# Performance work log

Hardware: AMD Instinct MI355X
Metric: run time of the kernel (lower is better)

Reference implementation:

```python
"""One inference step of a chunk-causal hybrid streaming encoder (1 layer), two request groups, shared weights.

Layer (sandwich norm + adaLN conditioning, parallel head groups):
  shift/scale/gate (x2) = silu(c) @ w_ada + b_ada
  h = RMSNorm_pre(x) * (1 + scale1) + shift1
  u = h @ w_in  -> columns [diff q | diff k | diff v | sb q | sb k | sb v]
  mix = concat(differential attention (4 heads, ALiBi, chunk mask), stick-breaking attention (8 heads, strictly causal))
  x = x + gate1 * RMSNorm_post(mix @ w_out)
  x = x + gate2 * RMSNorm_post(relu(h2 @ w_up)^2 @ w_down),  h2 = RMSNorm_pre(x) * (1 + scale2) + shift2

Inputs: x_prompt (BATCH, SEQ, D_MODEL), x_sample (DEC_BATCH, DEC_SEQ, D_MODEL),
  c_prompt (BATCH, D_MODEL), c_sample (DEC_BATCH, D_MODEL),
  cache_diff_k, cache_diff_v (DEPTH, DEC_BATCH, PAST_LEN, DIFF_HEADS, 2*HEAD_DIM),
  cache_sb_k, cache_sb_v (DEPTH, DEC_BATCH, PAST_LEN, SB_HEADS, HEAD_DIM), then weights.
Output tuple:
  (y_prompt (BATCH, SEQ, D_MODEL), y_sample (DEC_BATCH, DEC_SEQ, D_MODEL),
   diff_k_prompt, diff_v_prompt (DEPTH, BATCH, SEQ, DIFF_HEADS, 2*HEAD_DIM),
   sb_k_prompt, sb_v_prompt (DEPTH, BATCH, SEQ, SB_HEADS, HEAD_DIM),
   diff_k_sample, diff_v_sample (DEPTH, DEC_BATCH, DEC_SEQ, DIFF_HEADS, 2*HEAD_DIM),
   sb_k_sample, sb_v_sample (DEPTH, DEC_BATCH, DEC_SEQ, SB_HEADS, HEAD_DIM))
"""
import math
import jax, jax.numpy as jnp
from jax import lax
import numpy as np

D_MODEL = 1024
BATCH = 8
SEQ = 2048
DEPTH = 1
DEC_BATCH = 16
DEC_SEQ = 64
PAST_LEN = 2048

CHUNK = 64
Q_BLOCK = 128
HEAD_DIM = 64
DIFF_HEADS = 4
SB_HEADS = 8
DIFF_WIDTH = DIFF_HEADS * 2 * HEAD_DIM
SB_WIDTH = SB_HEADS * HEAD_DIM
MIX_WIDTH = DIFF_WIDTH + SB_WIDTH
IN_WIDTH = 3 * MIX_WIDTH
D_FF = 4 * D_MODEL
EPS = 1e-6
NEG = -1e30


def rmsnorm(x, g):
    xf = x.astype(jnp.float32)
    y = xf * lax.rsqrt(jnp.mean(xf * xf, axis=-1, keepdims=True) + EPS)
    return (y * g.astype(jnp.float32)).astype(x.dtype)


def alibi_slopes():
    return jnp.asarray(2.0 ** (-8.0 * np.arange(1, DIFF_HEADS + 1) / DIFF_HEADS), dtype=jnp.float32)


def lambda_init(layer):
    return 0.8 - 0.6 * math.exp(-0.3 * layer)


def modulate(c, w_ada, b_ada):
    m = jax.nn.silu(c) @ w_ada + b_ada
    return jnp.split(m[:, None, :], 6, axis=-1)


def split_proj(u):
    b, t, _ = u.shape
    cuts = [DIFF_WIDTH, 2 * DIFF_WIDTH, 3 * DIFF_WIDTH, 3 * DIFF_WIDTH + SB_WIDTH, 3 * DIFF_WIDTH + 2 * SB_WIDTH]
    qd, kd, vd, qs, ks, vs = jnp.split(u, cuts, axis=-1)
    qd = qd.reshape(b, t, DIFF_HEADS, 2, HEAD_DIM)
    kd = kd.reshape(b, t, DIFF_HEADS, 2 * HEAD_DIM)
    vd = vd.reshape(b, t, DIFF_HEADS, 2 * HEAD_DIM)
    qs = qs.reshape(b, t, SB_HEADS, HEAD_DIM)
    ks = ks.reshape(b, t, SB_HEADS, HEAD_DIM)
    vs = vs.reshape(b, t, SB_HEADS, HEAD_DIM)
    return qd, kd, vd, qs, ks, vs


def mix_queries(qd, qs, q_pos, kd, vd, ks, vs, k_pos, lam, subln_g, lam_init):
    '''Both head groups for a block of queries against all given keys.
    qd (B,Tq,Hd,2,d), qs (B,Tq,Hs,d), kd/vd (B,Tk,Hd,2d), ks/vs (B,Tk,Hs,d). Returns (B,Tq,MIX_WIDTH) f32.'''
    f32 = jnp.float32
    b, tk = kd.shape[0], kd.shape[1]
    tq = qd.shape[1]
    scale = HEAD_DIM ** -0.5
    kd2 = kd.reshape(b, tk, DIFF_HEADS, 2, HEAD_DIM)
    s = jnp.einsum('bqhmd,bkhmd->bhmqk', qd.astype(f32), kd2.astype(f32)) * scale
    dist = jnp.abs(q_pos[:, None] - k_pos[None, :]).astype(f32)
    s = s - alibi_slopes()[None, :, None, None, None] * dist
    visible = (k_pos[None, :] // CHUNK) <= (q_pos[:, None] // CHUNK)
    p = jax.nn.softmax(jnp.where(visible, s, NEG), axis=-1)
    a = p[:, :, 0] - lam * p[:, :, 1]
    od = jnp.einsum('bhqk,bkhe->bqhe', a, vd.astype(f32))
    od = rmsnorm(od, subln_g) * (1.0 - lam_init)
    z = jnp.einsum('bqhd,bkhd->bhqk', qs.astype(f32), ks.astype(f32)) * scale
    earlier = k_pos[None, :] < q_pos[:, None]
    log_keep = jnp.where(earlier, jax.nn.log_sigmoid(-z), 0.0)
    between = lax.cumsum(log_keep, axis=3, reverse=True) - log_keep
    w = jnp.where(earlier, jnp.exp(jax.nn.log_sigmoid(z) + between), 0.0)
    osb = jnp.einsum('bhqk,bkhd->bqhd', w, vs.astype(f32))
    return jnp.concatenate([od.reshape(b, tq, DIFF_WIDTH), osb.reshape(b, tq, SB_WIDTH)], axis=-1)


def prompt_mix(qd, kd, vd, qs, ks, vs, lam, subln_g, lam_init):
    b, s = qd.shape[0], qd.shape[1]
    nblk = s // Q_BLOCK
    k_pos = jnp.arange(s)
    qd_blocks = qd.reshape(b, nblk, Q_BLOCK, DIFF_HEADS, 2, HEAD_DIM).swapaxes(0, 1)
    qs_blocks = qs.reshape(b, nblk, Q_BLOCK, SB_HEADS, HEAD_DIM).swapaxes(0, 1)

    def blk(args):
        i, qd_b, qs_b = args
        q_pos = i * Q_BLOCK + jnp.arange(Q_BLOCK)
        return mix_queries(qd_b, qs_b, q_pos, kd, vd, ks, vs, k_pos, lam, subln_g, lam_init)

    out = lax.map(blk, (jnp.arange(nblk), qd_blocks, qs_blocks))
    return out.swapaxes(0, 1).reshape(b, s, MIX_WIDTH)


def sample_mix(qd, kd, vd, qs, ks, vs, ck_d, cv_d, ck_s, cv_s, lam, subln_g, lam_init):
    past, t = ck_d.shape[1], qd.shape[1]
    q_pos = past + jnp.arange(t)
    k_pos = jnp.arange(past + t)
    kd_all = jnp.concatenate([ck_d.astype(kd.dtype), kd], axis=1)
    vd_all = jnp.concatenate([cv_d.astype(vd.dtype), vd], axis=1)
    ks_all = jnp.concatenate([ck_s.astype(ks.dtype), ks], axis=1)
    vs_all = jnp.concatenate([cv_s.astype(vs.dtype), vs], axis=1)
    return mix_queries(qd, qs, q_pos, kd_all, vd_all, ks_all, vs_all, k_pos, lam, subln_g, lam_init)


def pre(x, g, shift, scale):
    return rmsnorm(x, g) * (1.0 + scale) + shift


def post_add(x, y, g, gate):
    return x + gate * rmsnorm(y, g)


def ffn(h, w_up, w_down):
    return jnp.square(jax.nn.relu(h @ w_up)) @ w_down


def setup_inputs(seed: int = 0) -> dict:
    key = jax.random.key(seed)
    ks = jax.random.split(key, 24)
    f32 = jnp.float32
    nrm = lambda k, shape, s: jax.random.normal(k, shape, f32) * s
    gain = lambda k, shape: 1.0 + 0.1 * jax.random.normal(k, shape, f32)
    return {
        'x_prompt': nrm(ks[0], (BATCH, SEQ, D_MODEL), 1.0),
        'x_sample': nrm(ks[1], (DEC_BATCH, DEC_SEQ, D_MODEL), 1.0),
        'c_prompt': nrm(ks[2], (BATCH, D_MODEL), 1.0),
        'c_sample': nrm(ks[3], (DEC_BATCH, D_MODEL), 1.0),
        'cache_diff_k': nrm(ks[4], (DEPTH, DEC_BATCH, PAST_LEN, DIFF_HEADS, 2 * HEAD_DIM), 1.0),
        'cache_diff_v': nrm(ks[5], (DEPTH, DEC_BATCH, PAST_LEN, DIFF_HEADS, 2 * HEAD_DIM), 1.0),
        'cache_sb_k': nrm(ks[6], (DEPTH, DEC_BATCH, PAST_LEN, SB_HEADS, HEAD_DIM), 1.0),
        'cache_sb_v': nrm(ks[7], (DEPTH, DEC_BATCH, PAST_LEN, SB_HEADS, HEAD_DIM), 1.0),
        'w_ada': nrm(ks[8], (DEPTH, D_MODEL, 6 * D_MODEL), 0.2 * D_MODEL ** -0.5),
        'b_ada': nrm(ks[9], (DEPTH, 6 * D_MODEL), 0.02),
        'g_pre_mix': gain(ks[10], (DEPTH, D_MODEL)),
        'g_post_mix': gain(ks[11], (DEPTH, D_MODEL)),
        'w_in': nrm(ks[12], (DEPTH, D_MODEL, IN_WIDTH), D_MODEL ** -0.5),
        'lambda_q1': nrm(ks[13], (DEPTH, HEAD_DIM), 0.1),
        'lambda_k1': nrm(ks[14], (DEPTH, HEAD_DIM), 0.1),
        'lambda_q2': nrm(ks[15], (DEPTH, HEAD_DIM), 0.1),
        'lambda_k2': nrm(ks[16], (DEPTH, HEAD_DIM), 0.1),
        'diff_subln_g': gain(ks[17], (DEPTH, 2 * HEAD_DIM)),
        'w_out': nrm(ks[18], (DEPTH, MIX_WIDTH, D_MODEL), MIX_WIDTH ** -0.5),
        'g_pre_ffn': gain(ks[19], (DEPTH, D_MODEL)),
        'g_post_ffn': gain(ks[20], (DEPTH, D_MODEL)),
        'w_up': nrm(ks[21], (DEPTH, D_MODEL, D_FF), D_MODEL ** -0.5),
        'w_down': nrm(ks[22], (DEPTH, D_FF, D_MODEL), D_FF ** -0.5),
    }


def reference(x_prompt, x_sample, c_prompt, c_sample, cache_diff_k, cache_diff_v, cache_sb_k, cache_sb_v,
              w_ada, b_ada, g_pre_mix, g_post_mix, w_in, lambda_q1, lambda_k1, lambda_q2, lambda_k2,
              diff_subln_g, w_out, g_pre_ffn, g_post_ffn, w_up, w_down):
    hp, hs = x_prompt, x_sample
    dkp, dvp, skp, svp, dks, dvs, sks, svs = [], [], [], [], [], [], [], []
    for l in range(DEPTH):
        lam_init = lambda_init(l)
        f32 = jnp.float32
        lam = (jnp.exp(jnp.sum(lambda_q1[l].astype(f32) * lambda_k1[l].astype(f32)))
               - jnp.exp(jnp.sum(lambda_q2[l].astype(f32) * lambda_k2[l].astype(f32))) + lam_init)
        sh1p, sc1p, ga1p, sh2p, sc2p, ga2p = modulate(c_prompt, w_ada[l], b_ada[l])
        sh1s, sc1s, ga1s, sh2s, sc2s, ga2s = modulate(c_sample, w_ada[l], b_ada[l])
        qd, kd, vd, qs, ks_, vs = split_proj(pre(hp, g_pre_mix[l], sh1p, sc1p) @ w_in[l])
        mix_p = prompt_mix(qd, kd, vd, qs, ks_, vs, lam, diff_subln_g[l], lam_init).astype(hp.dtype)
        hp = post_add(hp, mix_p @ w_out[l], g_post_mix[l], ga1p)
        hp = post_add(hp, ffn(pre(hp, g_pre_ffn[l], sh2p, sc2p), w_up[l], w_down[l]), g_post_ffn[l], ga2p)
        dkp.append(kd); dvp.append(vd); skp.append(ks_); svp.append(vs)
        qd, kd, vd, qs, ks_, vs = split_proj(pre(hs, g_pre_mix[l], sh1s, sc1s) @ w_in[l])
        mix_s = sample_mix(qd, kd, vd, qs, ks_, vs, cache_diff_k[l], cache_diff_v[l], cache_sb_k[l], cache_sb_v[l],
                           lam, diff_subln_g[l], lam_init).astype(hs.dtype)
        hs = post_add(hs, mix_s @ w_out[l], g_post_mix[l], ga1s)
        hs = post_add(hs, ffn(pre(hs, g_pre_ffn[l], sh2s, sc2s), w_up[l], w_down[l]), g_post_ffn[l], ga2s)
        dks.append(kd); dvs.append(vd); sks.append(ks_); svs.append(vs)
    diff_k_prompt = jnp.stack(dkp)
    diff_v_prompt = jnp.stack(dvp)
    sb_k_prompt = jnp.stack(skp)
    sb_v_prompt = jnp.stack(svp)
    diff_k_sample = jnp.stack(dks)
    diff_v_sample = jnp.stack(dvs)
    sb_k_sample = jnp.stack(sks)
    sb_v_sample = jnp.stack(svs)
    return (hp, hs, diff_k_prompt, diff_v_prompt, sb_k_prompt, sb_v_prompt,
            diff_k_sample, diff_v_sample, sb_k_sample, sb_v_sample)
```

## Files before the change

### kernel.hip

```cpp
#include <hip/hip_runtime.h>
#include <hip/hip_cooperative_groups.h>
#include <cstdio>
#include <cstdint>
namespace cg = cooperative_groups;
namespace pg8 {
#define PG8_LAS __attribute__((address_space(3)))
typedef unsigned short bf16_t;
typedef short bf16x8 __attribute__((ext_vector_type(8)));
typedef float f32x4 __attribute__((ext_vector_type(4)));
typedef unsigned u32x4 __attribute__((ext_vector_type(4)));
constexpr int BM = 256, BK = 64, HALF = 128, HTB = HALF * BK * 2  , STAGE_BYTES = 8 * HTB, NXCD = 8, WGM = 8;

__host__ __device__ __forceinline__ int lds_byte(int r, int c) { const int st = (r >> 4) * 2 + (c >> 5), rr = r & 15, cc = c & 31, ob = rr * 64 + cc * 2; return st * 1024 + (ob ^ (((ob >> 9) & 1) << 5)); }
__host__ __device__ __forceinline__ void stage_rc(int b, int& R, int& C) { const int st = b / 1024, sb = b % 1024, swz = sb ^ (((sb >> 9) & 1) << 5); R = (st >> 1) * 16 + swz / 64; C = (st & 1) * 32 + (swz % 64) / 2; }
__host__ __device__ __forceinline__ int perm32(int rho) { const int n = rho >> 4, i = rho & 15; return 8 * (i >> 2) + 4 * n + (i & 3); }

struct Unit { int pm, pn, k0, kn, ks; };
struct Gemm { const bf16_t* A; const bf16_t* Bt; int M, N, K; };

struct StaticOrder {
    int nM, nN, nwg, G, c, kt;
    __host__ __device__ void init(int M, int N, int G_, int c_, int K_) { nM = M / BM; nN = N / BM; nwg = nM * nN; G = G_; c = c_; kt = K_ / BK; }
    __host__ __device__ bool next(int i, Unit& u) const {
        const long L = (long)i * G + c; if (L >= nwg) return false;
// ... 28 lines not shown
    const f32x2 s = (v * v) * (-0.72134752044f);
    f32x2 e; e.x = __builtin_amdgcn_exp2f(s.x); e.y = __builtin_amdgcn_exp2f(s.y);
    const f32x2 m = v * (q * e), r = v - m;
    f32x2 o; o.x = v.x < 0.f ? m.x : r.x; o.y = v.y < 0.f ? m.y : r.y; return o;
}

template <int ACT  > struct EpiBf16 {
    static constexpr bool PERM = true, AFTER_DRAIN = false; static_assert(ACT == 0 || ACT == 1, "EpiBf16: ACT is 0 (none) or 1 (gelu_pk)");
    bf16_t* O; int ldc; const float* bias; int split_cols; size_t split_stride; float scale0;
    __device__ __forceinline__ void operator()(const f32x4 (&acc)[2][2][4][2], const Unit& u, int wr, int wc, int fr, int fq) const {
        const int row0 = u.pm * BM + wr * 64 + fr; int colt = u.pn * BM; bf16_t* base = O;
        float sc = 1.f; if (split_cols) { const int t = colt / split_cols; base += (size_t)t * split_stride; colt -= t * split_cols; if (t == 0) sc = scale0; }
        const int col0 = colt + wc * 32 + 8 * fq, bcol0 = u.pn * BM + wc * 32 + 8 * fq;
        f32x4 bv[2][2];
#pragma unroll
        for (int bj = 0; bj < 2; ++bj)
#pragma unroll
            for (int n = 0; n < 2; ++n) bv[bj][n] = bias ? *(const f32x4*)(bias + bcol0 + bj * HALF + 4 * n) : (f32x4){0.f, 0.f, 0.f, 0.f};
#pragma unroll
        for (int ai = 0; ai < 2; ++ai)
#pragma unroll
            for (int m = 0; m < 4; ++m) { bf16_t* rowp = base + (size_t)(row0 + ai * HALF + m * 16) * ldc + col0;
#pragma unroll
                for (int bj = 0; bj < 2; ++bj) { f32x4 v0 = acc[ai][bj][m][0] + bv[bj][0], v1 = acc[ai][bj][m][1] + bv[bj][1];
                    if (ACT == 1) { f32x2 a = gelu_pk((f32x2){v0[0], v0[1]}), b = gelu_pk((f32x2){v0[2], v0[3]}), c = gelu_pk((f32x2){v1[0], v1[1]}), d = gelu_pk((f32x2){v1[2], v1[3]});
                        v0 = (f32x4){a.x, a.y, b.x, b.y}; v1 = (f32x4){c.x, c.y, d.x, d.y}; }
                    v0 = v0 * sc; v1 = v1 * sc; u32x4 w; w.x = cvt_pk_bf16(v0[0], v0[1]); w.y = cvt_pk_bf16(v0[2], v0[3]); w.z = cvt_pk_bf16(v1[0], v1[1]); w.w = cvt_pk_bf16(v1[2], v1[3]);
                    *(u32x4*)(rowp + bj * HALF) = w; } }
    }
};

template <class Epi, class Sched, bool ALIGN_EPI = false, bool SP2 = false>
__device__ __forceinline__ void gemm_phase(PG8_LAS unsigned char* lds, const Gemm g, const Sched& S, const Epi& E) {
    const int tid = threadIdx.x, wid = __builtin_amdgcn_readfirstlane(tid >> 6), lane = tid & 63, wr = wid >> 2, wc = wid & 3, fr = lane & 15, fq = lane >> 4;
    const int K = g.K;
    unsigned voffA[2], voffB[2];
#pragma unroll
    for (int i = 0; i < 2; ++i) { int R, C; stage_rc(tid * 16 + i * 8192, R, C); const int Rb = Epi::PERM ? ((R & ~31) + perm32(R & 31)) : R;
        voffA[i] = (unsigned)(R * K + C) * 2u; voffB[i] = (unsigned)(Rb * K + C) * 2u; }
    const size_t kstep = (size_t)(BK * 2);
    const size_t hstep = (size_t)HALF * K * 2;
    const size_t tstep = 2 * hstep;
    const unsigned ldsw = (unsigned)wid * 1024u;
    const int aoff = lds_byte(wr * 64 + fr, fq * 8), boff = lds_byte(wc * 32 + fr, fq * 8);
#define PG8_SA(b, h) (((b) * 2 + (h)) * HTB)
#define PG8_SB(b, h) ((4 + (b) * 2 + (h)) * HTB)
#define PG8_STAGE(bufoff, gbase, voff) do { _Pragma("unroll") for (int _i = 0; _i < 2; ++_i) \
        __builtin_amdgcn_global_load_lds((const unsigned*)((const char*)(gbase) + (voff)[_i]), (PG8_LAS unsigned*)(lds + (bufoff) + ldsw + _i * 8192), 16, 0, 0); } while (0)
#define PG8_LDA(dst, b, h) do { _Pragma("unroll") for (int m = 0; m < 4; ++m) _Pragma("unroll") for (int k = 0; k < 2; ++k) dst[m][k] = *(const PG8_LAS bf16x8*)(lds + PG8_SA(b, h) + aoff + m * 2048 + k * 1024); } while (0)
#define PG8_LDB(dst, b, h) do { _Pragma("unroll") for (int n = 0; n < 2; ++n) _Pragma("unroll") for (int k = 0; k < 2; ++k) dst[n][k] = *(const PG8_LAS bf16x8*)(lds + PG8_SB(b, h) + boff + n * 2048 + k * 1024); } while (0)
#define PG8_MMA(ai, bj, At, Bt) do { __builtin_amdgcn_s_setprio(1); _Pragma("unroll") for (int m = 0; m < 4; ++m) _Pragma("unroll") for (int n = 0; n < 2; ++n) _Pragma("unroll") for (int k = 0; k < 2; ++k) \
        acc[ai][bj][m][n] = __builtin_amdgcn_mfma_f32_16x16x32_bf16(Bt[n][k], At[m][k], acc[ai][bj][m][n], 0, 0, 0); __builtin_amdgcn_s_setprio(0); } while (0)
#define PG8_WAIT_V(n) asm volatile("s_waitcnt vmcnt(" #n ")" ::: "memory")
#define PG8_WAIT_L(n) asm volatile("s_waitcnt lgkmcnt(" #n ")" ::: "memory")
#define PG8_BAR __builtin_amdgcn_s_barrier()
#define PG8_SCHED __builtin_amdgcn_sched_barrier(0)
    Unit cur, nxt; int ui = 0;
    if (!S.next(0, cur)) return;
    f32x4 acc[2][2][4][2];
#pragma unroll
    for (int a = 0; a < 2; ++a)
#pragma unroll
        for (int b = 0; b < 2; ++b)
#pragma unroll
            for (int m = 0; m < 4; ++m)
#pragma unroll
                for (int n = 0; n < 2; ++n) acc[a][b][m][n] = (f32x4){0.f, 0.f, 0.f, 0.f};
// ... 275 lines not shown
    const f32x4* gp = (const f32x4*)gpost + lane; const f32x4* ga = (const f32x4*)(mb + 2 * DM) + lane;
    float s2 = 0.f; f32x4* orow = (f32x4*)outrow + lane;
#pragma unroll
    for (int j = 0; j < 4; ++j) { x1[j] = xr[64 * j] + ga[64 * j] * (y[j] * r1 * gp[64 * j]); orow[64 * j] = x1[j];
        s2 += (x1[j].x * x1[j].x + x1[j].y * x1[j].y) + (x1[j].z * x1[j].z + x1[j].w * x1[j].w); }
    const float r2 = rsqrtf(wave_sum(s2) * (1.f / DM) + EPS);
    const f32x4* g2 = (const f32x4*)gpre2 + lane; const f32x4* sh = (const f32x4*)(mb + 3 * DM) + lane; const f32x4* sc = (const f32x4*)(mb + 4 * DM) + lane;
    u32x2* o8 = (u32x2*)xnrow + lane;
#pragma unroll
    for (int j = 0; j < 4; ++j) { const f32x4 h = x1[j] * r2 * g2[64 * j] * (sc[64 * j] + 1.f) + sh[64 * j]; u32x2 w; w.x = cvtpk(h.x, h.y); w.y = cvtpk(h.z, h.w); o8[64 * j] = w; }
}
DI void p8_row(const void* yrow, int nsum, const float* mod, const float* gpost, float* outrow, int bi, int lane) {
    f32x4 y[4]; float s = 0.f;
#pragma unroll
    for (int j = 0; j < 4; ++j) { y[j] = load_y(yrow, nsum, lane, j);
        s += (y[j].x * y[j].x + y[j].y * y[j].y) + (y[j].z * y[j].z + y[j].w * y[j].w); }
    const float r1 = rsqrtf(wave_sum(s) * (1.f / DM) + EPS);
    const f32x4* gp = (const f32x4*)gpost + lane; const f32x4* ga = (const f32x4*)(mod + (size_t)bi * NMOD + 5 * DM) + lane; f32x4* orow = (f32x4*)outrow + lane;
#pragma unroll
    for (int j = 0; j < 4; ++j) orow[64 * j] = orow[64 * j] + ga[64 * j] * (y[j] * r1 * gp[64 * j]);
}

namespace att {
#define MFMA32(a, b, c) __builtin_amdgcn_mfma_f32_32x32x16_bf16((a), (b), (c), 0, 0, 0)
typedef short v4i16_t __attribute__((ext_vector_type(4)));
DI unsigned off_b(unsigned row, unsigned ch) { return 256u * row + 16u * (ch ^ (((row & 3u) << 2) | ((row >> 2) & 3u))); }
DI s16x4 trr(const LAS char* p) { return __builtin_bit_cast(s16x4, __builtin_amdgcn_ds_read_tr16_b64_v4i16((LAS v4i16_t*)p)); }
DI bf16x8 cat8(s16x4 lo, s16x4 hi) { return (bf16x8){lo[0], lo[1], lo[2], lo[3], hi[0], hi[1], hi[2], hi[3]}; }
template <int S> DI bf16x8 pack8(const f32x16& x) { u32x4 p; p[0] = cvtpk(x[8 * S], x[8 * S + 1]); p[1] = cvtpk(x[8 * S + 2], x[8 * S + 3]); p[2] = cvtpk(x[8 * S + 4], x[8 * S + 5]); p[3] = cvtpk(x[8 * S + 6], x[8 * S + 7]); return __builtin_bit_cast(bf16x8, p); }
DI u32x4 cvt8(u32x4 a, u32x4 b) {
    u32x4 o; o.x = cvtpk(__uint_as_float(a.x), __uint_as_float(a.y)); o.y = cvtpk(__uint_as_float(a.z), __uint_as_float(a.w));
    o.z = cvtpk(__uint_as_float(b.x), __uint_as_float(b.y)); o.w = cvtpk(__uint_as_float(b.z), __uint_as_float(b.w)); return o; }

struct Ctx {
    const bf16_t* U; bf16_t* MIX;
    const float *cdk, *cdv, *csk, *csv;
    const float* subg; float lam;
};

DI void diff_unit(const Ctx& C, LAS char* lds, bool sample, int b, int hh, int u) {
    int tid_ = threadIdx.x; asm volatile("" : "+v"(tid_));
    const int tid = tid_, lane = tid & 63, r = lane & 31, h = lane >> 5, w = __builtin_amdgcn_readfirstlane(tid >> 6);
    const int qblk = w >> 1, map = w & 1;
    const bool active = sample ? (w < 4) : true;
    const int ncache = sample ? 32 : 0;
    const int tokbase = sample ? MP + b * DSEQ : b * SEQ;
    const int cbase = b * PAST;
    const int Tmax = sample ? 32 : 2 * u + 1;
    const int qrel = sample ? 32 * qblk : 128 * u + 32 * qblk;
    const int Tw = sample ? 32 : (qrel >> 6);
    const int qpos = (sample ? PAST : 0) + qrel + r;
    const int qrow = tokbase + (active ? qrel : 0) + r;
    bf16x8 qf[4];
#pragma unroll
    for (int ds = 0; ds < 4; ++ds) qf[ds] = *(const bf16x8*)(C.U + (size_t)qrow * NIN + hh * 128 + map * 64 + 16 * ds + 8 * h);
    unsigned kaddr[4];
    { const unsigned x = ((r & 3u) << 2) | ((r >> 2) & 3u);
#pragma unroll
      for (int ds = 0; ds < 4; ++ds) kaddr[ds] = 256u * r + 16u * ((unsigned)(2 * (4 * map + ds) + h) ^ x); }
    unsigned vaddr[2][4];
    { const unsigned blk = (lane >> 4) & 1, q = (lane & 15) >> 2, p = lane & 3;
#pragma unroll
      for (int t = 0; t < 2; ++t)
#pragma unroll
          for (int c = 0; c < 4; ++c) vaddr[t][c] = off_b(8 * t + 4 * h + q, 4 * c + 2 * blk + (p >> 1)) + 8 * (p & 1); }
    const int srow = tid >> 4, sch = tid & 15;
    const unsigned sdst0 = off_b(srow, sch), sdst1 = off_b(srow + 32, sch);
    u32x4 st[4];
    auto issue_bf = [&](int t) {
        const bf16_t* g0 = C.U + (size_t)(tokbase + 64 * (t - ncache) + srow) * NIN + hh * 128 + sch * 8 + 512; const bf16_t* g1 = g0 + (size_t)32 * NIN;
        st[0] = *(const u32x4*)g0; st[1] = *(const u32x4*)g1; st[2] = *(const u32x4*)(g0 + 512); st[3] = *(const u32x4*)(g1 + 512);
    };
    auto commit_bf = [&](int buf) {
        LAS char* kimg = lds + buf * 32768; LAS char* vimg = kimg + 16384;
        *(LAS u32x4*)(kimg + sdst0) = st[0]; *(LAS u32x4*)(kimg + sdst1) = st[1]; *(LAS u32x4*)(vimg + sdst0) = st[2]; *(LAS u32x4*)(vimg + sdst1) = st[3];
    };
    auto issue_f32 = [&](int t, int isv) {
        const float* src = isv ? C.cdv : C.cdk;
        const size_t o0 = (size_t)(cbase + 64 * t + srow) * 512 + hh * 128 + sch * 8, o1 = o0 + (size_t)32 * 512;
        st[0] = *(const u32x4*)(src + o0); st[1] = *(const u32x4*)(src + o0 + 4); st[2] = *(const u32x4*)(src + o1); st[3] = *(const u32x4*)(src + o1 + 4);
    };
    auto commit_f32 = [&](int buf, int isv) {
        LAS char* img = lds + buf * 32768 + (isv ? 16384 : 0);
        *(LAS u32x4*)(img + sdst0) = cvt8(st[0], st[1]); *(LAS u32x4*)(img + sdst1) = cvt8(st[2], st[3]);
    };
    const float slope = __builtin_amdgcn_exp2f(-2.f * (float)(hh + 1));
    const float sl2 = slope * LOG2E;
    f32x16 o[4];
#pragma unroll
    for (int dt = 0; dt < 4; ++dt)
#pragma unroll
        for (int i = 0; i < 16; ++i) o[dt][i] = 0.f;
    float mrun = 0.f, lrun = 0.f;

    if (Tmax < ncache) { issue_f32(Tmax, 0); commit_f32(0, 0); issue_f32(Tmax, 1); commit_f32(0, 1); } else { issue_bf(Tmax); commit_bf(0); }
    __syncthreads();
    int cur = 0;
    for (int t = Tmax; t >= 0; --t) {
        const bool comp = active && t <= Tw;
        const bool nf32 = (t - 1) < ncache;
        const LAS char* kimg = lds + cur * 32768; const LAS char* vimg = kimg + 16384;
        bf16x8 P[4];
        if (t > 0) { if (nf32) issue_f32(t - 1, 0); else issue_bf(t - 1); }
        if (comp) {
            const bool diag = (t == Tw);
            f32x16 s0, s1;
            const float kb0 = sl2 * (float)(64 * t + 4 * h) - mrun;
            if (!diag) {
#pragma unroll
                for (int i = 0; i < 16; ++i) { const float ci = (float)((i & 3) + 8 * (i >> 2)); s0[i] = __builtin_fmaf(sl2, ci, kb0); s1[i] = __builtin_fmaf(sl2, ci + 32.f, kb0); }
            } else {
                float dq = (float)(qpos - 64 * t - 4 * h); asm volatile("" : "+v"(dq));
                const float m2 = -2.f * sl2;
#pragma unroll
                for (int i = 0; i < 16; ++i) { const float ci = (float)((i & 3) + 8 * (i >> 2));
                    s0[i] = __builtin_fmaf(m2, fmaxf(ci - dq, 0.f), __builtin_fmaf(sl2, ci, kb0)); s1[i] = __builtin_fmaf(m2, fmaxf(ci + 32.f - dq, 0.f), __builtin_fmaf(sl2, ci + 32.f, kb0)); }
            }
#pragma unroll
            for (int ds = 0; ds < 4; ++ds) {
                const bf16x8 k0 = *(const LAS bf16x8*)(kimg + kaddr[ds]); const bf16x8 k1 = *(const LAS bf16x8*)(kimg + kaddr[ds] + 8192);
                s0 = MFMA32(k0, qf[ds], s0); s1 = MFMA32(k1, qf[ds], s1); }
            float mx = fmaxf(s0[0], s1[0]);
#pragma unroll
            for (int i = 1; i < 16; ++i) mx = fmaxf(mx, fmaxf(s0[i], s1[i]));
            mx = xswap_max(mx);
            if (diag || __any(mx > 0.f)) {
                const float dl = diag ? mx : fmaxf(mx, 0.f), alpha = diag ? 0.f : __builtin_amdgcn_exp2f(-dl); mrun += dl; lrun *= alpha;
#pragma unroll
                for (int i = 0; i < 16; ++i) { s0[i] -= dl; s1[i] -= dl; }
#pragma unroll
                for (int dt = 0; dt < 4; ++dt)
#pragma unroll
                    for (int i = 0; i < 16; ++i) o[dt][i] *= alpha; }
            float ps = 0.f;
#pragma unroll
            for (int i = 0; i < 16; ++i) { s0[i] = __builtin_amdgcn_exp2f(s0[i]); s1[i] = __builtin_amdgcn_exp2f(s1[i]); ps += s0[i] + s1[i]; }
            lrun += ps;
            P[0] = pack8<0>(s0); P[1] = pack8<1>(s0); P[2] = pack8<0>(s1); P[3] = pack8<1>(s1);
        }
        if (t > 0 && nf32) { commit_f32(cur ^ 1, 0); issue_f32(t - 1, 1); }
        if (comp) {
#pragma unroll
            for (int dt = 0; dt < 4; ++dt)
#pragma unroll
                for (int ks = 0; ks < 4; ++ks) { const s16x4 lo = trr(vimg + vaddr[0][dt] + 4096 * ks), hi = trr(vimg + vaddr[1][dt] + 4096 * ks);
                    o[dt] = MFMA32(cat8(lo, hi), P[ks], o[dt]); }
        }
        if (t > 0) { if (nf32) commit_f32(cur ^ 1, 1); else commit_bf(cur ^ 1); }
        __syncthreads();
        cur ^= 1;
    }
    const float inv = 1.f / xswap_add(lrun);
    LAS float* X = (LAS float*)(lds + (w >> 1) * 16384);
    if (active && map == 1) { const float f = C.lam * inv;
#pragma unroll
        for (int dt = 0; dt < 4; ++dt)
#pragma unroll
            for (int i = 0; i < 16; ++i) X[(dt * 16 + i) * 64 + lane] = o[dt][i] * f; }
    __syncthreads();
    if (active && map == 0) { float ss = 0.f;
#pragma unroll
        for (int dt = 0; dt < 4; ++dt)
#pragma unroll
            for (int i = 0; i < 16; ++i) { const float v = o[dt][i] * inv - X[(dt * 16 + i) * 64 + lane]; o[dt][i] = v; ss += v * v; }
        ss = xswap_add(ss);
        const float rn = rsqrtf(ss * (1.f / 128.f) + EPS) * 0.8f;
        bf16_t* orow = C.MIX + (size_t)qrow * DM + hh * 128;
#pragma unroll
        for (int dt = 0; dt < 4; ++dt)
#pragma unroll
            for (int g = 0; g < 4; ++g) { const int d = 32 * dt + 8 * g + 4 * h; const f32x4 gg = *(const f32x4*)(C.subg + d);
                u32x2 wv; wv.x = cvtpk(o[dt][4 * g] * rn * gg.x, o[dt][4 * g + 1] * rn * gg.y); wv.y = cvtpk(o[dt][4 * g + 2] * rn * gg.z, o[dt][4 * g + 3] * rn * gg.w);
                *(u32x2*)(orow + d) = wv; } }
    __syncthreads();
}

constexpr float SB_THR = -150.f;
DI void sb_unit(const Ctx& C, LAS char* lds, bool sample, int b, int hh, int qb) {
    int tid_ = threadIdx.x; asm volatile("" : "+v"(tid_));
    const int tid = tid_, lane = tid & 63, r = lane & 31, h = lane >> 5, w = __builtin_amdgcn_readfirstlane(tid >> 6);
    const bool active = sample ? (w < 2) : true;
    const int ncache = sample ? 32 : 0;
    const int tokbase = sample ? MP + b * DSEQ : b * SEQ;
    const int cbase = b * PAST;
    const int Tmax = sample ? 32 : 4 * qb + 3;
    const int qrel = sample ? 32 * w : 256 * qb + 32 * w;
    const int Tw = sample ? 32 : (qrel >> 6);
    const int qi = (qrel & 63) + r;
    const int qrow = tokbase + (active ? qrel : 0) + r;
    LAS unsigned* flags = (LAS unsigned*)(lds + 32768);
    bf16x8 qf[4];
#pragma unroll
    for (int ds = 0; ds < 4; ++ds) qf[ds] = *(const bf16x8*)(C.U + (size_t)qrow * NIN + 1536 + hh * 64 + 16 * ds + 8 * h);
    unsigned kaddr[4];
    { const unsigned x = ((r & 3u) << 2) | ((r >> 2) & 3u);
#pragma unroll
      for (int ds = 0; ds < 4; ++ds) kaddr[ds] = 256u * r + 16u * ((unsigned)(2 * ds + h) ^ x); }
    unsigned vaddr[2][2];
    { const unsigned blk = (lane >> 4) & 1, q = (lane & 15) >> 2, p = lane & 3;
#pragma unroll
      for (int t = 0; t < 2; ++t)
#pragma unroll
          for (int c = 0; c < 2; ++c) vaddr[t][c] = off_b(8 * t + 4 * h + q, 4 * (c + 2) + 2 * blk + (p >> 1)) + 8 * (p & 1); }
    bf16x8 tri[2];
#pragma unroll
    for (int s = 0; s < 2; ++s)
#pragma unroll
        for (int j = 0; j < 8; ++j) tri[s][j] = ((16 * s + 8 * (j >> 2) + 4 * h + (j & 3)) > r) ? (short)0x3F80 : (short)0;
    const int srow = tid >> 4, sch = tid & 15;
    const unsigned sdst0 = off_b(srow, sch), sdst1 = off_b(srow + 32, sch);
    const int scol = (sch < 8) ? (2048 + hh * 64 + sch * 8) : (2560 + hh * 64 + (sch - 8) * 8);
    const float* csrc = (sch < 8) ? C.csk : C.csv;
    u32x4 st[4];
    auto issue = [&](int t) {
        if (t < ncache) {
            const size_t o0 = (size_t)(cbase + 64 * t + srow) * 512 + hh * 64 + (sch & 7) * 8, o1 = o0 + (size_t)32 * 512;
            st[0] = *(const u32x4*)(csrc + o0); st[1] = *(const u32x4*)(csrc + o0 + 4); st[2] = *(const u32x4*)(csrc + o1); st[3] = *(const u32x4*)(csrc + o1 + 4);
        } else {
            const bf16_t* g0 = C.U + (size_t)(tokbase + 64 * (t - ncache) + srow) * NIN + scol;
            st[0] = *(const u32x4*)g0; st[1] = *(const u32x4*)(g0 + (size_t)32 * NIN);
        }
    };
    auto commit = [&](int t, int buf) {
        LAS char* img = lds + buf * 16384;
        if (t < ncache) { *(LAS u32x4*)(img + sdst0) = cvt8(st[0], st[1]); *(LAS u32x4*)(img + sdst1) = cvt8(st[2], st[3]); }
        else { *(LAS u32x4*)(img + sdst0) = st[0]; *(LAS u32x4*)(img + sdst1) = st[1]; }
    };
    f32x16 o[2];
#pragma unroll
    for (int dt = 0; dt < 2; ++dt)
#pragma unroll
        for (int i = 0; i < 16; ++i) o[dt][i] = 0.f;
    float R = 0.f;

    issue(Tmax); commit(Tmax, 0); __syncthreads();
    int cur = 0;
    for (int t = Tmax; t >= 0; --t) {
        if (t > 0) issue(t - 1);
        unsigned done = active ? 0u : 1u;
        if (active && t <= Tw) {
            const LAS char* img = lds + cur * 16384;
            const bool diag = (t == Tw);
            bf16x8 P[4];
            float carry = R;
            float tsum = 0.f;
#define SB_HALF(KT) { \
                f32x16 z; _Pragma("unroll") for (int i = 0; i < 16; ++i) z[i] = 0.f; \
                _Pragma("unroll") for (int ds = 0; ds < 4; ++ds) { const bf16x8 kf = *(const LAS bf16x8*)(img + kaddr[ds] + 8192 * (KT)); z = MFMA32(kf, qf[ds], z); } \
                f32x16 ln; float sm = 0.f; \
                if (!diag) { \
                    _Pragma("unroll") for (int i = 0; i < 16; ++i) { const float e = __builtin_amdgcn_exp2f(-fabsf(z[i])); \
                        const float sp = fmaxf(z[i], 0.f) + __builtin_amdgcn_logf(1.f + e); ln[i] = -sp; z[i] -= sp; sm -= sp; } \
                } else { \
                    _Pragma("unroll") for (int i = 0; i < 16; ++i) { const float e = __builtin_amdgcn_exp2f(-fabsf(z[i])); \
                        const float sp = fmaxf(z[i], 0.f) + __builtin_amdgcn_logf(1.f + e); \
                        const bool earlier = (32 * (KT) + (i & 3) + 8 * (i >> 2) + 4 * h) < qi; \
                        ln[i] = earlier ? -sp : 0.f; z[i] = earlier ? (z[i] - sp) : -1e30f; sm += ln[i]; } \
                } \
                sm = xswap_add(sm); \
                f32x16 bt; _Pragma("unroll") for (int i = 0; i < 16; ++i) bt[i] = carry; \
                bt = MFMA32(tri[0], pack8<0>(ln), bt); bt = MFMA32(tri[1], pack8<1>(ln), bt); \
                _Pragma("unroll") for (int i = 0; i < 16; ++i) z[i] = __builtin_amdgcn_exp2f(z[i] + bt[i]); \
                P[2 * (KT)] = pack8<0>(z); P[2 * (KT) + 1] = pack8<1>(z); \
                carry += sm; tsum += sm; }
            SB_HALF(1)
            SB_HALF(0)
#undef SB_HALF
            R += tsum;
#pragma unroll
            for (int dt = 0; dt < 2; ++dt)
#pragma unroll
                for (int ks = 0; ks < 4; ++ks) { const s16x4 lo = trr(img + vaddr[0][dt] + 4096 * ks), hi = trr(img + vaddr[1][dt] + 4096 * ks);
                    o[dt] = MFMA32(cat8(lo, hi), P[ks], o[dt]); }
            done = __all(R < SB_THR) ? 1u : 0u;
        }
        if (lane == 0) flags[(cur << 3) + w] = done;
        if (t > 0) commit(t - 1, cur ^ 1);
        __syncthreads();
        bool alld = true;
#pragma unroll
        for (int k = 0; k < 8; ++k) alld = alld && (flags[(cur << 3) + k] != 0u);
        cur ^= 1;
        if (alld) break;
    }
    if (active) {
        bf16_t* orow = C.MIX + (size_t)qrow * DM + 512 + hh * 64;
#pragma unroll
        for (int dt = 0; dt < 2; ++dt)
#pragma unroll
            for (int g = 0; g < 4; ++g) { const int d = 32 * dt + 8 * g + 4 * h;
                u32x2 wv; wv.x = cvtpk(o[dt][4 * g], o[dt][4 * g + 1]); wv.y = cvtpk(o[dt][4 * g + 2], o[dt][4 * g + 3]);
                *(u32x2*)(orow + d) = wv; }
    }
    __syncthreads();
}
constexpr int N_DS = 64, N_DP = 512, N_SP = 512, N_SS = 128, N_UNITS = N_DS + N_DP + N_SP + N_SS;
}

#define XB_TMO      128
#define XB_XCNT(j)  (256  + 64 * (j))
#define XB_XSUB(j)  (1280 + 64 * (j))
#define XB_XGEN(j)  (2304 + 64 * (j))
#define XB_TOP      3328
#define XB_TOPGEN   3392
#define XCD_BAR_WORDS 3456
#define XB_SPIN_CAP (1u << 18)

__device__ __forceinline__ unsigned xb_ld(unsigned* p)              { return __hip_atomic_load(p, __ATOMIC_RELAXED, __HIP_MEMORY_SCOPE_AGENT); }
__device__ __forceinline__ unsigned xb_add(unsigned* p, unsigned v) { return __hip_atomic_fetch_add(p, v, __ATOMIC_RELAXED, __HIP_MEMORY_SCOPE_AGENT); }
__device__ __forceinline__ unsigned xb_xcc_id() { return (unsigned)__builtin_amdgcn_s_getreg((3 << 11) | 20) & 0xFu; }
#define XB_SPIN(cond, bar) do { unsigned _sp = 0; while (cond) { __builtin_amdgcn_s_sleep(1); \
    if ((++_sp & 255u) == 0u) { if (xb_ld(&(bar)[XB_TMO])) break; if (_sp > XB_SPIN_CAP) { atomicAdd(&(bar)[XB_TMO], 1u); break; } } } } while (0)

struct XcdBarrier {
    unsigned* bar; unsigned x;
    volatile LAS unsigned* st;
// ... 19 lines not shown
}

__device__ __forceinline__ void xcd_barrier(const XcdBarrier& b) {
    asm volatile("s_waitcnt vmcnt(0)" ::: "memory");
    __syncthreads();
    if (threadIdx.x == 0) {
        unsigned* bar = b.bar;
        __builtin_amdgcn_s_waitcnt(0);
        unsigned nloc = b.st[0], nx = b.st[1];
        if (nloc == 0u) { xcd_barrier_complete(bar, b.x, nloc, nx); b.st[0] = nloc; b.st[1] = nx; }
        const unsigned old = xb_add(&bar[XB_XSUB(b.x)], 1u);
        const unsigned gen = old / nloc;
        if (old + 1u == (gen + 1u) * nloc) {
            __builtin_amdgcn_fence(__ATOMIC_RELEASE, "agent");
            asm volatile("s_waitcnt vmcnt(0)" ::: "memory");
            const unsigned og = xb_add(&bar[XB_TOP], 1u);
            const unsigned tg = og / nx;
            if (og + 1u == (tg + 1u) * nx) xb_add(&bar[XB_TOPGEN], 1u);
            else XB_SPIN(xb_ld(&bar[XB_TOPGEN]) == tg, bar);
            __builtin_amdgcn_fence(__ATOMIC_ACQUIRE, "agent");
            xb_add(&bar[XB_XGEN(b.x)], 1u);
            asm volatile("s_waitcnt vmcnt(0)" ::: "memory");
        } else {
            XB_SPIN(xb_ld(&bar[XB_XGEN(b.x)]) == gen, bar);
            __builtin_amdgcn_fence(__ATOMIC_ACQUIRE, "agent");
            asm volatile("s_waitcnt vmcnt(0)" ::: "memory");
        }
    }
    __syncthreads();
}

struct Params { const float* in[23]; float* out; unsigned char* ws; };

__global__ void __launch_bounds__(512, 2) fwd_megakernel(Params p) {
    extern __shared__ __attribute__((aligned(16))) unsigned char lds_raw[];
    cg::grid_group grid = cg::this_grid();
    LAS unsigned char* lds = (LAS unsigned char*)lds_raw;
    const int tid = threadIdx.x, lane = tid & 63, wave = __builtin_amdgcn_readfirstlane(tid >> 6);
    const int G = gridDim.x, NGW = G * 8, gw = wave * G + (int)blockIdx.x;
    unsigned char* ws = p.ws;
    unsigned* ctl = (unsigned*)(ws + WS_CTL);
    float* mod = (float*)(ws + WS_MOD);
    bf16_t* Win_t = (bf16_t*)(ws + WS_WIN); bf16_t* Wout_t = (bf16_t*)(ws + WS_WOUT); bf16_t* Wup_t = (bf16_t*)(ws + WS_WUP); bf16_t* Wdn_t = (bf16_t*)(ws + WS_WDN);
    bf16_t* XN = (bf16_t*)(ws + WS_XN); bf16_t* U = (bf16_t*)(ws + WS_U); bf16_t* MIX = (bf16_t*)(ws + WS_MIX); bf16_t* HB = (bf16_t*)(ws + WS_HB);
    float* Y = (float*)(ws + WS_Y); float* YP = (float*)(ws + WS_YP);
    const float* xp = p.in[0]; const float* xs = p.in[1];
    volatile LAS unsigned* bst = (volatile LAS unsigned*)(lds + LDS_MISC + 32);
    if (tid < 2) bst[tid] = 0u;
    __syncthreads();
    XcdBarrier bar = xcd_barrier_post(ctl + CW_BAR, bst);

    constexpr int rall = 0;
    {
        LAS float* scr = (LAS float*)(lds + wave * 16384);
        constexpr int I_MOD = NMOD / 32, I_IN = (DM / 64) * (NIN / 32), I_OUT = (DM / 64) * (DM / 32), I_UP = (DM / 64) * (DFF / 32), I_DN = (DFF / 64) * (DM / 32);
        constexpr int NITEMS = I_IN + I_OUT + I_UP + I_DN;
        for (int rep = 0; rep < REP_P0; ++rep) {
        for (int it = (int)blockIdx.x; it < I_MOD; it += G) p0_modulate_block(p.in[2], p.in[3], p.in[8], p.in[9], mod, lds, it, tid, lane, wave);
        for (int it = gw; it < NITEMS; it += NGW) {
            int r = it;
            if (r < I_IN) { p0_transpose_item(p.in[12], DM, NIN, Win_t, scr, r, lane); continue; } r -= I_IN;
            if (r < I_OUT) { p0_transpose_item(p.in[18], DM, DM, Wout_t, scr, r, lane); continue; } r -= I_OUT;
            if (r < I_UP) { p0_transpose_item(p.in[21], DM, DFF, Wup_t, scr, r, lane); continue; } r -= I_UP;
            p0_transpose_item(p.in[22], DFF, DM, Wdn_t, scr, r, lane);
        }
        }
    }
    if (p.ws == nullptr) grid.sync();
    xcd_barrier(bar);
    for (int rep = 0; rep < REP_SYNC; ++rep) xcd_barrier(bar);
    for (int rep = 0; rep < REP_ROW; ++rep)
    for (int row = gw; row < MT; row += NGW) {
        const float* xr = row < MP ? xp + (size_t)row * DM : xs + (size_t)(row - MP) * DM;
        p1_row(xr, mod, p.in[10], XN + (size_t)row * DM, row_bi(row), lane);
    }
    xcd_barrier(bar);
    {
        pg8::Gemm g{XN, Win_t, MT, NIN, DM}; pg8::StaticOrder S; S.init(MT, NIN, G, (int)blockIdx.x, DM);
        pg8::EpiQKV E{U, p.out};
        pg8::gemm_phase<pg8::EpiQKV, pg8::StaticOrder, true, true>(lds, g, S, E);
#if REP_GEMM > 1 || defined(REP_G1)
        __syncthreads(); pg8::gemm_phase<pg8::EpiQKV, pg8::StaticOrder, true, true>(lds, g, S, E);
#endif
    }
    xcd_barrier(bar);
#ifndef NO_ATT
    {
        att::Ctx C; C.U = U; C.MIX = MIX; C.cdk = p.in[4]; C.cdv = p.in[5]; C.csk = p.in[6]; C.csv = p.in[7]; C.subg = p.in[17];
        { const float a = p.in[13][lane] * p.in[14][lane], bq = p.in[15][lane] * p.in[16][lane];
          C.lam = __expf(wave_sum(a)) - __expf(wave_sum(bq)) + 0.2f; }
        LAS unsigned* qword = (LAS unsigned*)(lds + LDS_MISC);
        for (int rep = 0; rep < REP_ATT; ++rep)
        for (;;) {
            if (tid == 0) qword[0] = atomicAdd(ctl + rep + 4 * rall, 1u);
            __syncthreads();
            const int idx = (int)qword[0];
            __syncthreads();
            if (idx >= att::N_UNITS) break;
            bool is_diff, sample; int ub, uh, uu;
            if (idx < att::N_DS) { is_diff = true; sample = true; ub = idx >> 2; uh = idx & 3; uu = 0; }
            else if (idx < att::N_DS + att::N_DP) { const int j = idx - att::N_DS; is_diff = true; sample = false; ub = (j & 31) >> 2; uh = j & 3; uu = 15 - (j >> 5); }
            else if (idx < att::N_DS + att::N_DP + att::N_SP) { const int j = idx - att::N_DS - att::N_DP; is_diff = false; sample = false; ub = (j & 63) >> 3; uh = j & 7; uu = 7 - (j >> 6); }
            else { const int j = idx - att::N_DS - att::N_DP - att::N_SP; is_diff = false; sample = true; ub = j >> 3; uh = j & 7; uu = 0; }
#ifdef ATT_MASK
            if (rep > 0) { const int cls = is_diff ? (sample ? 1 : 2) : (sample ? 8 : 4); if (!(cls & ATT_MASK)) continue; }
#endif
            if (is_diff) att::diff_unit(C, (LAS char*)lds, sample, ub, uh, uu);
            else att::sb_unit(C, (LAS char*)lds, sample, ub, uh, uu);
        }
    }
#endif
    xcd_barrier(bar);
    {
        pg8::Gemm g{MIX, Wout_t, MT, DM, DM}; pg8::SplitOrder S; S.init(MP, MT, DM, G, (int)blockIdx.x, DM, NSPLIT_O);
        pg8::EpiF32 E{Y, DM, YP};
        pg8::gemm_phase<pg8::EpiF32, pg8::SplitOrder, true, true>(lds, g, S, E);
#if REP_GEMM > 1 || defined(REP_G2)
        __syncthreads(); pg8::gemm_phase<pg8::EpiF32, pg8::SplitOrder, true, true>(lds, g, S, E);
#endif
    }
    xcd_barrier(bar);
    for (int rep = 0; rep < REP_ROW; ++rep)
    for (int row = gw; row < MT; row += NGW) {
// ... 49 lines not shown
```

Baseline: 883.3 us.

## Stream prompt attention K/V tiles via direct global-to-LDS DMA with 4-deep ring

For prompt (non-sample) diff and stick-breaking attention units, K/V tiles are now loaded straight from U into LDS with global_load_lds into a 4-slot ring buffer, with three tiles prefetched ahead. Waits use vmcnt plus raw s_barrier in place of the register-staged issue/commit double buffer. This removes the VGPR round trip and the per-tile commit stores. V-address tables are reduced to one register set by recomputing the second half with an XOR. Smaller edits read kernel args through the kernarg pointer and make lambda scalar via readfirstlane. The sample path keeps the old staging, and the larger LDS ring moves the SB flags offset, which raises LDS footprint.

Result: faster. 858.8 us (-2.8%).

```diff
diff --git a/kernel.hip b/kernel.hip
--- a/kernel.hip
+++ b/kernel.hip
@@ -84,7 +84,8 @@
 
 template <class Epi, class Sched, bool ALIGN_EPI = false, bool SP2 = false>
 __device__ __forceinline__ void gemm_phase(PG8_LAS unsigned char* lds, const Gemm g, const Sched& S, const Epi& E) {
-    const int tid = threadIdx.x, wid = __builtin_amdgcn_readfirstlane(tid >> 6), lane = tid & 63, wr = wid >> 2, wc = wid & 3, fr = lane & 15, fq = lane >> 4;
+    int tid_ = threadIdx.x; asm volatile("" : "+v"(tid_));
+    const int tid = tid_, wid = __builtin_amdgcn_readfirstlane(tid >> 6), lane = tid & 63, wr = wid >> 2, wc = wid & 3, fr = lane & 15, fq = lane >> 4;
     const int K = g.K;
     unsigned voffA[2], voffB[2];
 #pragma unroll
@@ -426,6 +427,9 @@
     u32x4 o; o.x = cvtpk(__uint_as_float(a.x), __uint_as_float(a.y)); o.y = cvtpk(__uint_as_float(a.z), __uint_as_float(a.w));
     o.z = cvtpk(__uint_as_float(b.x), __uint_as_float(b.y)); o.w = cvtpk(__uint_as_float(b.z), __uint_as_float(b.w)); return o; }
 
+DI void dma16(const void* g, LAS char* l) { __builtin_amdgcn_global_load_lds((const unsigned*)g, (LAS unsigned*)l, 16, 0, 0); }
+#define ATT_WAITV(n) asm volatile("s_waitcnt vmcnt(" #n ")" ::: "memory")
+#define ATT_BAR() do { asm volatile("s_waitcnt lgkmcnt(0)" ::: "memory"); __builtin_amdgcn_s_barrier(); asm volatile("" ::: "memory"); } while (0)
 struct Ctx {
     const bf16_t* U; bf16_t* MIX;
     const float *cdk, *cdv, *csk, *csv;
@@ -452,12 +456,10 @@
     { const unsigned x = ((r & 3u) << 2) | ((r >> 2) & 3u);
 #pragma unroll
       for (int ds = 0; ds < 4; ++ds) kaddr[ds] = 256u * r + 16u * ((unsigned)(2 * (4 * map + ds) + h) ^ x); }
-    unsigned vaddr[2][4];
+    unsigned vaddr[4];
     { const unsigned blk = (lane >> 4) & 1, q = (lane & 15) >> 2, p = lane & 3;
 #pragma unroll
-      for (int t = 0; t < 2; ++t)
-#pragma unroll
-          for (int c = 0; c < 4; ++c) vaddr[t][c] = off_b(8 * t + 4 * h + q, 4 * c + 2 * blk + (p >> 1)) + 8 * (p & 1); }
+      for (int c = 0; c < 4; ++c) vaddr[c] = off_b(4 * h + q, 4 * c + 2 * blk + (p >> 1)) + 8 * (p & 1); }
     const int srow = tid >> 4, sch = tid & 15;
     const unsigned sdst0 = off_b(srow, sch), sdst1 = off_b(srow + 32, sch);
     u32x4 st[4];
@@ -487,16 +489,8 @@
         for (int i = 0; i < 16; ++i) o[dt][i] = 0.f;
     float mrun = 0.f, lrun = 0.f;
 
-    if (Tmax < ncache) { issue_f32(Tmax, 0); commit_f32(0, 0); issue_f32(Tmax, 1); commit_f32(0, 1); } else { issue_bf(Tmax); commit_bf(0); }
-    __syncthreads();
-    int cur = 0;
-    for (int t = Tmax; t >= 0; --t) {
-        const bool comp = active && t <= Tw;
-        const bool nf32 = (t - 1) < ncache;
-        const LAS char* kimg = lds + cur * 32768; const LAS char* vimg = kimg + 16384;
-        bf16x8 P[4];
-        if (t > 0) { if (nf32) issue_f32(t - 1, 0); else issue_bf(t - 1); }
-        if (comp) {
+    bf16x8 P[4];
+    auto qk_part = [&](int t, const LAS char* kimg) {
             const bool diag = (t == Tw);
             f32x16 s0, s1;
             const float kb0 = sl2 * (float)(64 * t + 4 * h) - mrun;
@@ -531,18 +525,42 @@
             for (int i = 0; i < 16; ++i) { s0[i] = __builtin_amdgcn_exp2f(s0[i]); s1[i] = __builtin_amdgcn_exp2f(s1[i]); ps += s0[i] + s1[i]; }
             lrun += ps;
             P[0] = pack8<0>(s0); P[1] = pack8<1>(s0); P[2] = pack8<0>(s1); P[3] = pack8<1>(s1);
+    };
+    auto pv_part = [&](const LAS char* vimg) {
+#pragma unroll
+            for (int dt = 0; dt < 4; ++dt)
+#pragma unroll
+                for (int ks = 0; ks < 4; ++ks) { const s16x4 lo = trr(vimg + vaddr[dt] + 4096 * ks), hi = trr(vimg + (vaddr[dt] ^ 32u) + 2048 + 4096 * ks);
+                    o[dt] = MFMA32(cat8(lo, hi), P[ks], o[dt]); }
+    };
+    if (sample) {
+        issue_bf(Tmax); commit_bf(0);
+        __syncthreads();
+        int cur = 0;
+        for (int t = Tmax; t >= 0; --t) {
+            const bool comp = active && t <= Tw;
+            const LAS char* kimg = lds + cur * 32768; const LAS char* vimg = kimg + 16384;
+            if (t > 0) issue_f32(t - 1, 0);
+            if (comp) qk_part(t, kimg);
+            if (t > 0) { commit_f32(cur ^ 1, 0); issue_f32(t - 1, 1); }
+            if (comp) pv_part(vimg);
+            if (t > 0) commit_f32(cur ^ 1, 1);
+            __syncthreads();
+            cur ^= 1;
         }
-        if (t > 0 && nf32) { commit_f32(cur ^ 1, 0); issue_f32(t - 1, 1); }
-        if (comp) {
-#pragma unroll
-            for (int dt = 0; dt < 4; ++dt)
-#pragma unroll
-                for (int ks = 0; ks < 4; ++ks) { const s16x4 lo = trr(vimg + vaddr[0][dt] + 4096 * ks), hi = trr(vimg + vaddr[1][dt] + 4096 * ks);
-                    o[dt] = MFMA32(cat8(lo, hi), P[ks], o[dt]); }
+    } else {
+        const int drow = 4 * w + (lane >> 4); const unsigned dch = (unsigned)(lane & 15) ^ ((((unsigned)drow & 3u) << 2) | (((unsigned)drow >> 2) & 3u));
+        const char* gsrc = (const char*)(C.U + (size_t)(tokbase + drow) * NIN + 512 + hh * 128 + dch * 8);
+        auto dma_tile = [&](int t) { const char* tb = gsrc + (size_t)t * (64 * NIN * 2); LAS char* sd = lds + (t & 3) * 32768 + w * 1024;
+            dma16(tb, sd); dma16(tb + 32 * NIN * 2, sd + 8192); dma16(tb + 1024, sd + 16384); dma16(tb + 1024 + 32 * NIN * 2, sd + 16384 + 8192); };
+        dma_tile(Tmax); if (Tmax >= 1) dma_tile(Tmax - 1); if (Tmax >= 2) dma_tile(Tmax - 2);
+        for (int t = Tmax; t >= 0; --t) {
+            if (t >= 2) ATT_WAITV(8); else if (t == 1) ATT_WAITV(4); else ATT_WAITV(0);
+            ATT_BAR();
+            if (t >= 3) dma_tile(t - 3);
+            if (t <= Tw) { const LAS char* kimg = lds + (t & 3) * 32768; qk_part(t, kimg); pv_part(kimg + 16384); }
         }
-        if (t > 0) { if (nf32) commit_f32(cur ^ 1, 1); else commit_bf(cur ^ 1); }
-        __syncthreads();
-        cur ^= 1;
+        ATT_BAR();
     }
     const float inv = 1.f / xswap_add(lrun);
     LAS float* X = (LAS float*)(lds + (w >> 1) * 16384);
@@ -582,7 +600,7 @@
     const int Tw = sample ? 32 : (qrel >> 6);
     const int qi = (qrel & 63) + r;
     const int qrow = tokbase + (active ? qrel : 0) + r;
-    LAS unsigned* flags = (LAS unsigned*)(lds + 32768);
+    LAS unsigned* flags = (LAS unsigned*)(lds + 65536);
     bf16x8 qf[4];
 #pragma unroll
     for (int ds = 0; ds < 4; ++ds) qf[ds] = *(const bf16x8*)(C.U + (size_t)qrow * NIN + 1536 + hh * 64 + 16 * ds + 8 * h);
@@ -590,12 +608,10 @@
     { const unsigned x = ((r & 3u) << 2) | ((r >> 2) & 3u);
 #pragma unroll
       for (int ds = 0; ds < 4; ++ds) kaddr[ds] = 256u * r + 16u * ((unsigned)(2 * ds + h) ^ x); }
-    unsigned vaddr[2][2];
+    unsigned vaddr[2];
     { const unsigned blk = (lane >> 4) & 1, q = (lane & 15) >> 2, p = lane & 3;
 #pragma unroll
-      for (int t = 0; t < 2; ++t)
-#pragma unroll
-          for (int c = 0; c < 2; ++c) vaddr[t][c] = off_b(8 * t + 4 * h + q, 4 * (c + 2) + 2 * blk + (p >> 1)) + 8 * (p & 1); }
+      for (int c = 0; c < 2; ++c) vaddr[c] = off_b(4 * h + q, 4 * (c + 2) + 2 * blk + (p >> 1)) + 8 * (p & 1); }
     bf16x8 tri[2];
 #pragma unroll
     for (int s = 0; s < 2; ++s)
@@ -627,13 +643,7 @@
         for (int i = 0; i < 16; ++i) o[dt][i] = 0.f;
     float R = 0.f;
 
-    issue(Tmax); commit(Tmax, 0); __syncthreads();
-    int cur = 0;
-    for (int t = Tmax; t >= 0; --t) {
-        if (t > 0) issue(t - 1);
-        unsigned done = active ? 0u : 1u;
-        if (active && t <= Tw) {
-            const LAS char* img = lds + cur * 16384;
+    auto tile_part = [&](int t, const LAS char* img) {
             const bool diag = (t == Tw);
             bf16x8 P[4];
             float carry = R;
@@ -664,18 +674,45 @@
 #pragma unroll
             for (int dt = 0; dt < 2; ++dt)
 #pragma unroll
-                for (int ks = 0; ks < 4; ++ks) { const s16x4 lo = trr(img + vaddr[0][dt] + 4096 * ks), hi = trr(img + vaddr[1][dt] + 4096 * ks);
+                for (int ks = 0; ks < 4; ++ks) { const s16x4 lo = trr(img + vaddr[dt] + 4096 * ks), hi = trr(img + (vaddr[dt] ^ 32u) + 2048 + 4096 * ks);
                     o[dt] = MFMA32(cat8(lo, hi), P[ks], o[dt]); }
-            done = __all(R < SB_THR) ? 1u : 0u;
+    };
+    if (sample) {
+        issue(Tmax); commit(Tmax, 0); __syncthreads();
+        int cur = 0;
+        for (int t = Tmax; t >= 0; --t) {
+            if (t > 0) issue(t - 1);
+            unsigned done = active ? 0u : 1u;
+            if (active && t <= Tw) { tile_part(t, lds + cur * 16384); done = __all(R < SB_THR) ? 1u : 0u; }
+            if (lane == 0) flags[(cur << 3) + w] = done;
+            if (t > 0) commit(t - 1, cur ^ 1);
+            __syncthreads();
+            bool alld = true;
+#pragma unroll
+            for (int k = 0; k < 8; ++k) alld = alld && (flags[(cur << 3) + k] != 0u);
+            cur ^= 1;
+            if (alld) break;
         }
-        if (lane == 0) flags[(cur << 3) + w] = done;
-        if (t > 0) commit(t - 1, cur ^ 1);
-        __syncthreads();
-        bool alld = true;
-#pragma unroll
-        for (int k = 0; k < 8; ++k) alld = alld && (flags[(cur << 3) + k] != 0u);
-        cur ^= 1;
-        if (alld) break;
+    } else {
+        const int drow = 4 * w + (lane >> 4); const unsigned dch = (unsigned)(lane & 15) ^ ((((unsigned)drow & 3u) << 2) | (((unsigned)drow >> 2) & 3u));
+        const char* gsrc = (const char*)(C.U + (size_t)(tokbase + drow) * NIN + ((dch < 8) ? (2048 + hh * 64 + dch * 8) : (2560 + hh * 64 + (dch - 8) * 8)));
+        auto dma_tile = [&](int t) { const char* tb = gsrc + (size_t)t * (64 * NIN * 2); LAS char* sd = lds + (t & 3) * 16384 + w * 1024;
+            dma16(tb, sd); dma16(tb + 32 * NIN * 2, sd + 8192); };
+        dma_tile(Tmax); dma_tile(Tmax - 1); dma_tile(Tmax - 2);
+        for (int t = Tmax; t >= 0; --t) {
+            if (t >= 2) ATT_WAITV(4); else if (t == 1) ATT_WAITV(2); else ATT_WAITV(0);
+            ATT_BAR();
+            if (t < Tmax) { bool alld = true;
+#pragma unroll
+                for (int k = 0; k < 8; ++k) alld = alld && (flags[(((t + 1) & 1) << 3) + k] != 0u);
+                if (alld) break; }
+            if (t >= 3) dma_tile(t - 3);
+            unsigned done = 0u;
+            if (t <= Tw) { tile_part(t, lds + (t & 3) * 16384); done = __all(R < SB_THR) ? 1u : 0u; }
+            if (lane == 0) flags[((t & 1) << 3) + w] = done;
+        }
+        ATT_WAITV(0);
+        ATT_BAR();
     }
     if (active) {
         bf16_t* orow = C.MIX + (size_t)qrow * DM + 512 + hh * 64;
@@ -761,7 +798,8 @@
 
 struct Params { const float* in[23]; float* out; unsigned char* ws; };
 
-__global__ void __launch_bounds__(512, 2) fwd_megakernel(Params p) {
+__global__ void __launch_bounds__(512, 2) fwd_megakernel(Params p_unused) {
+    const __attribute__((address_space(4))) Params& p = *(const __attribute__((address_space(4))) Params*)__builtin_amdgcn_kernarg_segment_ptr();
     extern __shared__ __attribute__((aligned(16))) unsigned char lds_raw[];
     cg::grid_group grid = cg::this_grid();
     LAS unsigned char* lds = (LAS unsigned char*)lds_raw;
@@ -817,7 +855,8 @@
     {
         att::Ctx C; C.U = U; C.MIX = MIX; C.cdk = p.in[4]; C.cdv = p.in[5]; C.csk = p.in[6]; C.csv = p.in[7]; C.subg = p.in[17];
         { const float a = p.in[13][lane] * p.in[14][lane], bq = p.in[15][lane] * p.in[16][lane];
-          C.lam = __expf(wave_sum(a)) - __expf(wave_sum(bq)) + 0.2f; }
+          const float lamv = __expf(wave_sum(a)) - __expf(wave_sum(bq)) + 0.2f;
+          C.lam = __uint_as_float(__builtin_amdgcn_readfirstlane(__float_as_uint(lamv))); }
         LAS unsigned* qword = (LAS unsigned*)(lds + LDS_MISC);
         for (int rep = 0; rep < REP_ATT; ++rep)
         for (;;) {
```
